# Optimization experiments

Measured on AMD Instinct MI355X. Metric: run time of the kernel, lower is better.

Reference implementation:

```python
"""Hybrid bidirectional encoder trunk: DEPTH post-norm (DeepNorm) layers.

Each layer:
  h = x @ W_in  (one combined projection, columns split among two head groups)
  group A: windowed grouped-query attention (+-128 tokens, per-head sink logit,
           T5 relative-position bias shared across layers), banded 128-blocks
  group B: 2-D neighbourhood attention over the token grid (row = t // GRID_W,
           col = t % GRID_W), clamped min(8,ROWS) x 16 window, gathered key rows,
           learned per-head 2-D relative-position bias
  y = concat(rmsnorm(A)*g_a, rmsnorm(B)*g_b) @ W_o
  x = LayerNorm(alpha*x + y)
  x = LayerNorm(alpha*x + PEER(x))   (product-key single-neuron experts)

Input  x: (BATCH, SEQ, D_MODEL) float32
Output   : (BATCH, SEQ, D_MODEL)
"""
import math
import jax, jax.numpy as jnp
from jax import lax

D_MODEL = 1024
BATCH = 8
SEQ = 4096
DEPTH = 4

MIX_WIDTH = D_MODEL
A_HEADS = 8
A_KV_HEADS = 2
A_GROUP = A_HEADS // A_KV_HEADS
B_HEADS = 8
HEAD_DIM = MIX_WIDTH // (A_HEADS + B_HEADS)
A_WIDTH = A_HEADS * HEAD_DIM
A_KV_WIDTH = A_KV_HEADS * HEAD_DIM
B_WIDTH = B_HEADS * HEAD_DIM
PROJ_WIDTH = A_WIDTH + 2 * A_KV_WIDTH + 3 * B_WIDTH
WINDOW = 128
BLOCK = 128
GRID_W = 64
NA_ROWS_MAX = 8
NA_COLS = 16
T5_BUCKETS = 32
T5_MAX_DIST = 128
PEER_HEADS = 8
PEER_N_KEYS = 128
PEER_N_EXPERTS = PEER_N_KEYS * PEER_N_KEYS
PEER_TOPK = 16
PEER_QDIM = 256
PEER_CHUNK = 128
ALPHA = (2 * DEPTH) ** 0.25
BETA = (8 * DEPTH) ** -0.25
LN_EPS = 1e-5
NEG = -1e30


def layer_norm(x, g, b):
    xf = x.astype(jnp.float32)
    mu = xf.mean(-1, keepdims=True)
    var = jnp.square(xf - mu).mean(-1, keepdims=True)
    return ((xf - mu) * lax.rsqrt(var + LN_EPS) * g + b).astype(x.dtype)


def rms_norm(x, g):
    xf = x.astype(jnp.float32)
    return (xf * lax.rsqrt(jnp.square(xf).mean(-1, keepdims=True) + LN_EPS) * g).astype(x.dtype)


def t5_bucket(rel):
    nb = T5_BUCKETS // 2
    max_exact = nb // 2
    ret = (rel > 0).astype(jnp.int32) * nb
    n = jnp.abs(rel).astype(jnp.int32)
    nf = jnp.maximum(n, 1).astype(jnp.float32)
    large = max_exact + (jnp.log(nf / max_exact) / math.log(T5_MAX_DIST / max_exact)
                         * (nb - max_exact)).astype(jnp.int32)
    large = jnp.minimum(large, nb - 1)
    return ret + jnp.where(n < max_exact, n, large)


def window_attention(q, k, v, sink, t5_table):
    b, t = q.shape[0], q.shape[1]
    nb = t // BLOCK
    pad = ((0, 0), (BLOCK, BLOCK), (0, 0), (0, 0))
    kp = jnp.pad(k, pad).reshape(b, nb + 2, BLOCK, A_KV_HEADS, HEAD_DIM)
    vp = jnp.pad(v, pad).reshape(b, nb + 2, BLOCK, A_KV_HEADS, HEAD_DIM)
    kw = jnp.concatenate([kp[:, :-2], kp[:, 1:-1], kp[:, 2:]], axis=2)
    vw = jnp.concatenate([vp[:, :-2], vp[:, 1:-1], vp[:, 2:]], axis=2)
    qb = q.reshape(b, nb, BLOCK, A_KV_HEADS, A_GROUP, HEAD_DIM)
    s = jnp.einsum('bnqkgd,bnskd->bnkgqs', qb, kw).astype(jnp.float32) * (HEAD_DIM ** -0.5)
    rel = (jnp.arange(3 * BLOCK)[None, :] - BLOCK) - jnp.arange(BLOCK)[:, None]
    bias = t5_table[t5_bucket(rel)].astype(jnp.float32)
    bias = bias.transpose(2, 0, 1).reshape(A_KV_HEADS, A_GROUP, BLOCK, 3 * BLOCK)
    key_pos = jnp.arange(nb)[:, None] * BLOCK + jnp.arange(3 * BLOCK)[None, :] - BLOCK
    in_range = (key_pos >= 0) & (key_pos < t)
    valid = (jnp.abs(rel) <= WINDOW)[None] & in_range[:, None, :]
    s = jnp.where(valid[None, :, None, None], s + bias, NEG)
    sk = sink.astype(jnp.float32).reshape(A_KV_HEADS, A_GROUP)[None, None, :, :, None, None]
    m = jnp.maximum(s.max(-1, keepdims=True), sk)
    e = jnp.exp(s - m)
    p = e / (e.sum(-1, keepdims=True) + jnp.exp(sk - m))
    o = jnp.einsum('bnkgqs,bnskd->bnqkgd', p.astype(v.dtype), vw)
    return o.reshape(b, t, A_WIDTH)


def neighbourhood_attention(q, k, v, rpb):
    b, t = q.shape[0], q.shape[1]
    rows = t // GRID_W
    kh = min(NA_ROWS_MAX, rows)
    qg = q.reshape(b, rows, GRID_W, B_HEADS, HEAD_DIM)
    kg = k.reshape(b, rows, GRID_W, B_HEADS, HEAD_DIM)
    vg = v.reshape(b, rows, GRID_W, B_HEADS, HEAD_DIM)
    r = jnp.arange(rows)
    row_start = jnp.clip(r - kh // 2, 0, rows - kh)
    key_rows = row_start[:, None] + jnp.arange(kh)[None, :]
    kr = kg[:, key_rows]
    vr = vg[:, key_rows]
    s = jnp.einsum('brqhd,brikhd->brhqik', qg, kr).astype(jnp.float32) * (HEAD_DIM ** -0.5)
    c = jnp.arange(GRID_W)
    col_start = jnp.clip(c - NA_COLS // 2, 0, GRID_W - NA_COLS)
    col_mask = (c[None, :] >= col_start[:, None]) & (c[None, :] < col_start[:, None] + NA_COLS)
    dr = key_rows - r[:, None] + (NA_ROWS_MAX - 1)
    dc = jnp.clip(c[None, :] - c[:, None], -(NA_COLS - 1), NA_COLS - 1) + (NA_COLS - 1)
    bias = rpb[:, dr[:, None, :, None], dc[None, :, None, :]].astype(jnp.float32)
    bias = bias.transpose(1, 0, 2, 3, 4)
    s = jnp.where(col_mask[:, None, :], s + bias[None], NEG)
    p = jax.nn.softmax(s.reshape(b, rows, B_HEADS, GRID_W, kh * GRID_W), axis=-1)
    p = p.reshape(b, rows, B_HEADS, GRID_W, kh, GRID_W).astype(v.dtype)
    o = jnp.einsum('brhqik,brikhd->brqhd', p, vr)
    return o.reshape(b, t, B_WIDTH)


def peer(x, w_q, sub_keys, u, v):
    b, t, d = x.shape
    n = b * t
    xf = x.reshape(n, d)
    q = (xf @ w_q).reshape(n, PEER_HEADS, 2, PEER_QDIM // 2)
    sc = jnp.einsum('nhpc,hpkc->nhpk', q, sub_keys).astype(jnp.float32)
    s_top, i_top = lax.top_k(sc, PEER_TOPK)
    cand = (s_top[:, :, 0, :, None] + s_top[:, :, 1, None, :]).reshape(n, PEER_HEADS, PEER_TOPK * PEER_TOPK)
    cand_idx = (i_top[:, :, 0, :, None] * PEER_N_KEYS + i_top[:, :, 1, None, :]).reshape(
        n, PEER_HEADS, PEER_TOPK * PEER_TOPK)
    fs, fpos = lax.top_k(cand, PEER_TOPK)
    eidx = jnp.take_along_axis(cand_idx, fpos, axis=-1)
    g = jax.nn.softmax(fs, axis=-1)
    nc = n // PEER_CHUNK

    def chunk_fn(args):
        xc, ec, gc = args
        h = jnp.einsum('cd,chkd->chk', xc, u[ec])
        a = (jax.nn.gelu(h.astype(jnp.float32), approximate=False) * gc).astype(xc.dtype)
        return jnp.einsum('chk,chkd->cd', a, v[ec])

    out = lax.map(chunk_fn, (xf.reshape(nc, PEER_CHUNK, d),
                             eidx.reshape(nc, PEER_CHUNK, PEER_HEADS, PEER_TOPK),
                             g.reshape(nc, PEER_CHUNK, PEER_HEADS, PEER_TOPK)))
    return out.reshape(b, t, d)


def setup_inputs(seed: int = 0) -> dict:
    key = jax.random.key(seed)
    ks = jax.random.split(key, 16)
    f32 = jnp.float32
    x = jax.random.normal(ks[0], (BATCH, SEQ, D_MODEL), f32)
    va0 = A_WIDTH + A_KV_WIDTH
    vb0 = A_WIDTH + 2 * A_KV_WIDTH + 2 * B_WIDTH
    col_scale = jnp.ones((PROJ_WIDTH,), f32).at[va0:va0 + A_KV_WIDTH].set(BETA).at[vb0:].set(BETA)
    w_in = jax.random.normal(ks[1], (DEPTH, D_MODEL, PROJ_WIDTH), f32) * (D_MODEL ** -0.5) * col_scale
    w_o = jax.random.normal(ks[2], (DEPTH, MIX_WIDTH, D_MODEL), f32) * (MIX_WIDTH ** -0.5) * BETA
    attn_sink = jax.random.normal(ks[3], (DEPTH, A_HEADS), f32) * 0.5
    na_rpb = jax.random.normal(ks[4], (DEPTH, B_HEADS, 2 * NA_ROWS_MAX - 1, 2 * NA_COLS - 1), f32) * 0.1
    t5_table = jax.random.normal(ks[5], (T5_BUCKETS, A_HEADS), f32) * 0.1
    gnorm_a = 1.0 + 0.02 * jax.random.normal(ks[6], (DEPTH, A_WIDTH), f32)
    gnorm_b = 1.0 + 0.02 * jax.random.normal(ks[7], (DEPTH, B_WIDTH), f32)
    ln1_g = 1.0 + 0.02 * jax.random.normal(ks[8], (DEPTH, D_MODEL), f32)
    ln1_b = 0.02 * jax.random.normal(ks[9], (DEPTH, D_MODEL), f32)
    ln2_g = 1.0 + 0.02 * jax.random.normal(ks[10], (DEPTH, D_MODEL), f32)
    ln2_b = 0.02 * jax.random.normal(ks[11], (DEPTH, D_MODEL), f32)
    peer_wq = jax.random.normal(ks[12], (DEPTH, D_MODEL, PEER_HEADS * PEER_QDIM), f32) * (D_MODEL ** -0.5)
    peer_keys = jax.random.normal(ks[13], (DEPTH, PEER_HEADS, 2, PEER_N_KEYS, PEER_QDIM // 2), f32) * (
        (PEER_QDIM // 2) ** -0.5)
    peer_u = jax.random.normal(ks[14], (DEPTH, PEER_N_EXPERTS, D_MODEL), f32) * (D_MODEL ** -0.5)
    peer_v = jax.random.normal(ks[15], (DEPTH, PEER_N_EXPERTS, D_MODEL), f32) * BETA * (PEER_HEADS ** -0.5)
    return {'x': x, 'w_in': w_in, 'w_o': w_o, 'attn_sink': attn_sink, 'na_rpb': na_rpb,
            't5_table': t5_table, 'gnorm_a': gnorm_a, 'gnorm_b': gnorm_b,
            'ln1_g': ln1_g, 'ln1_b': ln1_b, 'ln2_g': ln2_g, 'ln2_b': ln2_b,
            'peer_wq': peer_wq, 'peer_keys': peer_keys, 'peer_u': peer_u, 'peer_v': peer_v}


def reference(x, w_in, w_o, attn_sink, na_rpb, t5_table, gnorm_a, gnorm_b,
              ln1_g, ln1_b, ln2_g, ln2_b, peer_wq, peer_keys, peer_u, peer_v):
    b, t, _ = x.shape
    o1 = A_WIDTH
    o2 = o1 + A_KV_WIDTH
    o3 = o2 + A_KV_WIDTH
    o4 = o3 + B_WIDTH
    o5 = o4 + B_WIDTH
    for l in range(DEPTH):
        h = x @ w_in[l]
        qa = h[..., :o1].reshape(b, t, A_HEADS, HEAD_DIM)
        ka = h[..., o1:o2].reshape(b, t, A_KV_HEADS, HEAD_DIM)
        va = h[..., o2:o3].reshape(b, t, A_KV_HEADS, HEAD_DIM)
        qb = h[..., o3:o4].reshape(b, t, B_HEADS, HEAD_DIM)
        kb = h[..., o4:o5].reshape(b, t, B_HEADS, HEAD_DIM)
        vb = h[..., o5:].reshape(b, t, B_HEADS, HEAD_DIM)
        ya = window_attention(qa, ka, va, attn_sink[l], t5_table)
        yb = neighbourhood_attention(qb, kb, vb, na_rpb[l])
        mixed = jnp.concatenate([rms_norm(ya, gnorm_a[l]), rms_norm(yb, gnorm_b[l])], axis=-1) @ w_o[l]
        x = layer_norm(ALPHA * x + mixed, ln1_g[l], ln1_b[l])
        x = layer_norm(ALPHA * x + peer(x, peer_wq[l], peer_keys[l], peer_u[l], peer_v[l]), ln2_g[l], ln2_b[l])
    return x
```

## Files before the change

kernel.hip:

```cpp
#include <hip/hip_runtime.h>
#include <hip/hip_cooperative_groups.h>
#include <stdint.h>
#include <cstdio>
namespace cg = cooperative_groups;

typedef unsigned short bf16_t;
typedef short bf16x8 __attribute__((ext_vector_type(8)));
typedef float f32x4 __attribute__((ext_vector_type(4)));

constexpr int D = 1024, BATCH = 8, SEQ = 4096, DEPTH = 4, NTOK = BATCH * SEQ;
constexpr int HD = 64, PROJ = 2304;
constexpr int O1 = 512, O2 = 640, O3 = 768, O4 = 1280, O5 = 1792;
constexpr int PQ = 2048, NKEYS = 128, NEXP = 16384, TOPK = 16;
constexpr float LN_EPS = 1e-5f;
constexpr float NEGF = -1e30f;
constexpr float ALPHA = 1.6817928305074290f;

__device__ __forceinline__ bf16_t f2bf(float f) { unsigned u = __float_as_uint(f); return (bf16_t)((u + 0x7fffu + ((u >> 16) & 1u)) >> 16); }
__device__ __forceinline__ float bf2f(bf16_t h) { return __uint_as_float(((unsigned)h) << 16); }
__device__ __forceinline__ float wave_sum(float v) {
#pragma unroll
    for (int o = 1; o < 64; o <<= 1) v += __shfl_xor(v, o);
    return v;
}
__device__ __forceinline__ float wave_max(float v) {
#pragma unroll
    for (int o = 1; o < 64; o <<= 1) v = fmaxf(v, __shfl_xor(v, o));
    return v;
}


#define LAS __attribute__((address_space(3)))
typedef float f32x2 __attribute__((ext_vector_type(2)));
typedef unsigned u32x4 __attribute__((ext_vector_type(4)));
typedef unsigned u32x2 __attribute__((ext_vector_type(2)));
typedef float f32x16 __attribute__((ext_vector_type(16)));
constexpr float XS = 8.f, US = 64.f, VS = 16.f;
__device__ __forceinline__ unsigned pack4_fp8(f32x4 v, float sc) {
    v = v * sc;
#pragma unroll
    for (int i = 0; i < 4; ++i) v[i] = fminf(fmaxf(v[i], -448.f), 448.f);
    unsigned p = 0;
    p = __builtin_amdgcn_cvt_pk_fp8_f32(v[0], v[1], p, false);
    p = __builtin_amdgcn_cvt_pk_fp8_f32(v[2], v[3], p, true);
    return p;
}
constexpr int NTHREADS = 512, NWAVES = 8;
constexpr int LDS_BYTES = 147456;

struct Ctx { int tid, lane, wid, bid, G; unsigned char* lds; };
__device__ __forceinline__ Ctx make_ctx(unsigned char* lds) {
    Ctx c; int t = threadIdx.x; asm volatile("" : "+v"(t));
    c.tid = t; c.lane = t & 63; c.wid = __builtin_amdgcn_readfirstlane(t >> 6); c.bid = blockIdx.x; c.G = gridDim.x; c.lds = lds; return c;
}

__device__ __forceinline__ void transpose_item(const float* __restrict__ W, int K, int N, bf16_t* __restrict__ WT, float* scr, int item, int lane) {
    const int nblk = N / 32, kb = item / nblk, nb = item % nblk, k0 = 64 * kb, n0 = 32 * nb;
#pragma unroll 8
    for (int i = 0; i < 32; ++i) { const int kk = 2 * i + (lane >> 5); scr[kk * 33 + (lane & 31)] = W[(size_t)(k0 + kk) * N + n0 + (lane & 31)]; }
    __builtin_amdgcn_fence(__ATOMIC_RELEASE, "wavefront"); __builtin_amdgcn_wave_barrier(); __builtin_amdgcn_fence(__ATOMIC_ACQUIRE, "wavefront");
    const int c = lane & 7;
#pragma unroll
    for (int j = 0; j < 4; ++j) {
        const int n = (lane >> 3) + 8 * j; const float* sp = scr + (8 * c) * 33 + n;
        uint4 o;
        o.x = f2bf(sp[0 * 33]) | ((unsigned)f2bf(sp[1 * 33]) << 16); o.y = f2bf(sp[2 * 33]) | ((unsigned)f2bf(sp[3 * 33]) << 16);
        o.z = f2bf(sp[4 * 33]) | ((unsigned)f2bf(sp[5 * 33]) << 16); o.w = f2bf(sp[6 * 33]) | ((unsigned)f2bf(sp[7 * 33]) << 16);
        *(uint4*)(WT + (size_t)(n0 + n) * K + k0 + 8 * c) = o;
    }
    __builtin_amdgcn_fence(__ATOMIC_RELEASE, "wavefront"); __builtin_amdgcn_wave_barrier(); __builtin_amdgcn_fence(__ATOMIC_ACQUIRE, "wavefront");
}
__device__ __forceinline__ void phase_convert(const Ctx& c, const float* w_in, const float* w_o, const float* wq, const float* x, const float* pu, const float* pv,
                                              bf16_t* WinT, bf16_t* WoT, bf16_t* WqT, bf16_t* Xb, unsigned char* U8, unsigned char* V8, const float* keys, bf16_t* Kb) {
    float* scr = (float*)(c.lds + c.wid * 16384);
    const int gw = c.bid * NWAVES + c.wid, NGW = c.G * NWAVES;
    constexpr int I_IN = (D / 64) * (PROJ / 32), I_O = (D / 64) * (D / 32), I_Q = (D / 64) * (PQ / 32);
    constexpr int NIT = DEPTH * (I_IN + I_O + I_Q);
    for (int it = gw; it < NIT; it += NGW) {
        const int l = it / (I_IN + I_O + I_Q); int r = it % (I_IN + I_O + I_Q);
        if (r < I_IN) { transpose_item(w_in + (size_t)l * D * PROJ, D, PROJ, WinT + (size_t)l * PROJ * D, scr, r, c.lane); continue; } r -= I_IN;
        if (r < I_O) { transpose_item(w_o + (size_t)l * D * D, D, D, WoT + (size_t)l * D * D, scr, r, c.lane); continue; } r -= I_O;
        transpose_item(wq + (size_t)l * D * PQ, D, PQ, WqT + (size_t)l * PQ * D, scr, r, c.lane);
    }
    const size_t n4 = (size_t)NTOK * D / 4;
    for (size_t i = (size_t)c.bid * NTHREADS + c.tid; i < n4; i += (size_t)c.G * NTHREADS) {
        const f32x4 v = ((const f32x4*)x)[i];
        uint2 o; o.x = f2bf(v[0]) | ((unsigned)f2bf(v[1]) << 16); o.y = f2bf(v[2]) | ((unsigned)f2bf(v[3]) << 16);
        ((uint2*)Xb)[i] = o;
    }
    {
        const size_t k4 = (size_t)DEPTH * 8 * 2 * NKEYS * 128 / 4;
        for (size_t i = (size_t)c.bid * NTHREADS + c.tid; i < k4; i += (size_t)c.G * NTHREADS) {
            const f32x4 v = ((const f32x4*)keys)[i];
            uint2 o; o.x = f2bf(v[0]) | ((unsigned)f2bf(v[1]) << 16); o.y = f2bf(v[2]) | ((unsigned)f2bf(v[3]) << 16);
            ((uint2*)Kb)[i] = o;
        }
    }
    const size_t n32 = (size_t)DEPTH * NEXP * D / 32;
    for (size_t i = (size_t)c.bid * NTHREADS + c.tid; i < n32; i += (size_t)c.G * NTHREADS) {
        const f32x4* pa = (const f32x4*)pu + 8 * i; const f32x4* pb = (const f32x4*)pv + 8 * i;
        uint4 oa, ob0, ob1;
        unsigned wa[4];
#pragma unroll
        for (int k = 0; k < 4; ++k) {
            f32x4 a0 = pa[2 * k] * US, a1 = pa[2 * k + 1] * US;
#pragma unroll
            for (int e = 0; e < 4; ++e) { a0[e] = fminf(fmaxf(a0[e], -6.f), 6.f); a1[e] = fminf(fmaxf(a1[e], -6.f), 6.f); }
            unsigned p = 0;
            p = __builtin_amdgcn_cvt_scalef32_pk_fp4_f32(p, a0[0], a0[1], 1.0f, 0);
            p = __builtin_amdgcn_cvt_scalef32_pk_fp4_f32(p, a0[2], a0[3], 1.0f, 1);
            p = __builtin_amdgcn_cvt_scalef32_pk_fp4_f32(p, a1[0], a1[1], 1.0f, 2);
            p = __builtin_amdgcn_cvt_scalef32_pk_fp4_f32(p, a1[2], a1[3], 1.0f, 3);
            wa[k] = p;
        }
        oa.x = wa[0]; oa.y = wa[1]; oa.z = wa[2]; oa.w = wa[3];
        ob0.x = pack4_fp8(pb[0], VS); ob0.y = pack4_fp8(pb[1], VS); ob0.z = pack4_fp8(pb[2], VS); ob0.w = pack4_fp8(pb[3], VS);
        ob1.x = pack4_fp8(pb[4], VS); ob1.y = pack4_fp8(pb[5], VS); ob1.z = pack4_fp8(pb[6], VS); ob1.w = pack4_fp8(pb[7], VS);
        ((uint4*)U8)[i] = oa; ((uint4*)V8)[2 * i] = ob0; ((uint4*)V8)[2 * i + 1] = ob1;
    }
}


namespace pg8 {
#define PG8_LAS __attribute__((address_space(3)))
typedef unsigned short bf16_t;
typedef short bf16x8 __attribute__((ext_vector_type(8)));
typedef float f32x4 __attribute__((ext_vector_type(4)));
typedef unsigned u32x4 __attribute__((ext_vector_type(4)));
constexpr int BM = 256, BK = 64, HALF = 128, HTB = HALF * BK * 2  , STAGE_BYTES = 8 * HTB, NXCD = 8, WGM = 8;

__host__ __device__ __forceinline__ int lds_byte(int r, int c) { const int st = (r >> 4) * 2 + (c >> 5), rr = r & 15, cc = c & 31, ob = rr * 64 + cc * 2; return st * 1024 + (ob ^ (((ob >> 9) & 1) << 5)); }
__host__ __device__ __forceinline__ void stage_rc(int b, int& R, int& C) { const int st = b / 1024, sb = b % 1024, swz = sb ^ (((sb >> 9) & 1) << 5); R = (st >> 1) * 16 + swz / 64; C = (st & 1) * 32 + (swz % 64) / 2; }
__host__ __device__ __forceinline__ int perm32(int rho) { const int n = rho >> 4, i = rho & 15; return 8 * (i >> 2) + 4 * n + (i & 3); }

struct Unit { int pm, pn; };
struct Gemm { const bf16_t* A; const bf16_t* Bt; int M, N, K; };

struct StaticOrder {
    int nM, nN, nwg, G, c;
    __host__ __device__ void init(int M, int N, int G_, int c_) { nM = M / BM; nN = N / BM; nwg = nM * nN; G = G_; c = c_; }
    __host__ __device__ bool next(int i, Unit& u) const {
        const long L = (long)i * G + c; if (L >= nwg) return false;
        int wgid = (int)L; { const int q = nwg / NXCD, r = nwg % NXCD, xcd = wgid % NXCD, off = wgid / NXCD; wgid = (xcd < r ? xcd * (q + 1) : r * (q + 1) + (xcd - r) * q) + off; }
        const int nig = WGM * nN, gid = wgid / nig, fm = gid * WGM, gsz = (nM - fm) < WGM ? (nM - fm) : WGM;
        u.pm = fm + ((wgid % nig) % gsz); u.pn = (wgid % nig) / gsz; return true;
    }
    __device__ __forceinline__ void a_ready(const Unit&) const {}
    __device__ __forceinline__ void done(const Unit&) const {}
};

__device__ __forceinline__ unsigned cvt_pk_bf16(float lo, float hi) { unsigned r; asm volatile("v_cvt_pk_bf16_f32 %0, %1, %2" : "=v"(r) : "v"(lo), "v"(hi)); return r; }
typedef float f32x2 __attribute__((ext_vector_type(2)));
__device__ __forceinline__ f32x2 gelu_pk(f32x2 v) {
    const f32x2 av = __builtin_elementwise_abs(v), d = av * 0.2316418882f + 1.0f;
    f32x2 t; t.x = __builtin_amdgcn_rcpf(d.x); t.y = __builtin_amdgcn_rcpf(d.y);
    f32x2 q = t * 0.5307027145f + (-0.7265760135f); q = q * t + 0.7107068705f; q = q * t + (-0.142248368f); q = q * t + 0.127414796f; q = q * t;
    const f32x2 s = (v * v) * (-0.72134752044f);
    f32x2 e; e.x = __builtin_amdgcn_exp2f(s.x); e.y = __builtin_amdgcn_exp2f(s.y);
    const f32x2 m = v * (q * e), r = v - m;
    f32x2 o; o.x = v.x < 0.f ? m.x : r.x; o.y = v.y < 0.f ? m.y : r.y; return o;
}

template <int ACT  > struct EpiBf16 {
    static constexpr bool PERM = true, AFTER_DRAIN = false; static_assert(ACT == 0 || ACT == 1, "EpiBf16: ACT is 0 (none) or 1 (gelu_pk)");
    bf16_t* O; int ldc; const float* bias; int split_cols; size_t split_stride; float scale0;
    __device__ __forceinline__ void operator()(const f32x4 (&acc)[2][2][4][2], const Unit& u, int wr, int wc, int fr, int fq) const {
        const int row0 = u.pm * BM + wr * 64 + fr; int colt = u.pn * BM; bf16_t* base = O;
        float sc = 1.f; if (split_cols) { const int t = colt / split_cols; base += (size_t)t * split_stride; colt -= t * split_cols; if (t == 0) sc = scale0; }
        const int col0 = colt + wc * 32 + 8 * fq, bcol0 = u.pn * BM + wc * 32 + 8 * fq;
        f32x4 bv[2][2];
#pragma unroll
        for (int bj = 0; bj < 2; ++bj)
#pragma unroll
            for (int n = 0; n < 2; ++n) bv[bj][n] = bias ? *(const f32x4*)(bias + bcol0 + bj * HALF + 4 * n) : (f32x4){0.f, 0.f, 0.f, 0.f};
#pragma unroll
        for (int ai = 0; ai < 2; ++ai)
#pragma unroll
            for (int m = 0; m < 4; ++m) { bf16_t* rowp = base + (size_t)(row0 + ai * HALF + m * 16) * ldc + col0;
#pragma unroll
                for (int bj = 0; bj < 2; ++bj) { f32x4 v0 = acc[ai][bj][m][0] + bv[bj][0], v1 = acc[ai][bj][m][1] + bv[bj][1];
                    if (ACT == 1) { f32x2 a = gelu_pk((f32x2){v0[0], v0[1]}), b = gelu_pk((f32x2){v0[2], v0[3]}), c = gelu_pk((f32x2){v1[0], v1[1]}), d = gelu_pk((f32x2){v1[2], v1[3]});
                        v0 = (f32x4){a.x, a.y, b.x, b.y}; v1 = (f32x4){c.x, c.y, d.x, d.y}; }
                    v0 = v0 * sc; v1 = v1 * sc; u32x4 w; w.x = cvt_pk_bf16(v0[0], v0[1]); w.y = cvt_pk_bf16(v0[2], v0[3]); w.z = cvt_pk_bf16(v1[0], v1[1]); w.w = cvt_pk_bf16(v1[2], v1[3]);
                    *(u32x4*)(rowp + bj * HALF) = w; } }
    }
};

template <class Epi, class Sched, bool ALIGN_EPI = false, bool SP2 = false>
__device__ __forceinline__ void gemm_phase(PG8_LAS unsigned char* lds, const Gemm g, const Sched& S, const Epi& E) {
    int tid = threadIdx.x; asm volatile("" : "+v"(tid));
    const int wid = __builtin_amdgcn_readfirstlane(tid >> 6), lane = tid & 63, wr = wid >> 2, wc = wid & 3, fr = lane & 15, fq = lane >> 4;
    const int K = g.K, nt = K / BK;
    unsigned voffA[2], voffB[2];
#pragma unroll
    for (int i = 0; i < 2; ++i) { int R, C; stage_rc(tid * 16 + i * 8192, R, C); const int Rb = Epi::PERM ? ((R & ~31) + perm32(R & 31)) : R;
        voffA[i] = (unsigned)(R * K + C) * 2u; voffB[i] = (unsigned)(Rb * K + C) * 2u; }
    const size_t kstep = (size_t)(BK * 2);
    const size_t hstep = (size_t)HALF * K * 2;
    const size_t tstep = 2 * hstep;
    const unsigned ldsw = (unsigned)wid * 1024u;
    const int aoff = lds_byte(wr * 64 + fr, fq * 8), boff = lds_byte(wc * 32 + fr, fq * 8);
// ... 633 lines not shown
    const int lane = c.lane, r32 = lane & 31, hh = lane >> 5;
    for (int task = c.bid; task < 8 * (NTOK / 256); task += c.G) {
        const int h = task / (NTOK / 256), tb = task % (NTOK / 256);
        __syncthreads();
#pragma unroll
        for (int i = 0; i < 8; ++i) {
            const int ch = c.tid + NTHREADS * i, row = ch >> 4, cc = ch & 15;
            const u32x4 v = *(const u32x4*)(Kb + ((size_t)(h * 256 + row) * 128 + cc * 8));
            *(LAS u32x4*)(kl + row * 256 + ((cc ^ (row & 15)) << 4)) = v;
        }
        __syncthreads();
        const int tok = tb * 256 + c.wid * 32 + r32;
        float T0[16], T1[16];
#pragma unroll
        for (int p = 0; p < 2; ++p) {
            bf16x8 bq[8];
            const bf16_t* qrow = Qb + (size_t)tok * PQ + h * 256 + p * 128 + hh * 8;
#pragma unroll
            for (int ks = 0; ks < 8; ++ks) bq[ks] = *(const bf16x8*)(qrow + 16 * ks);
            f32x16 acc[4];
#pragma unroll
            for (int kt = 0; kt < 4; ++kt)
#pragma unroll
                for (int r = 0; r < 16; ++r) acc[kt][r] = 0.f;
#pragma unroll
            for (int ks = 0; ks < 8; ++ks) {
                const int swz = ((2 * ks + hh) ^ (r32 & 15)) << 4;
#pragma unroll
                for (int kt = 0; kt < 4; ++kt) {
                    const bf16x8 a = *(const LAS bf16x8*)(kl + (p * 128 + 32 * kt + r32) * 256 + swz);
                    acc[kt] = __builtin_amdgcn_mfma_f32_32x32x16_bf16(a, bq[ks], acc[kt], 0, 0, 0);
                }
            }
            float sc[4][16], loc[16], pr[16];
#pragma unroll
            for (int kt = 0; kt < 4; ++kt)
#pragma unroll
                for (int r = 0; r < 16; ++r) sc[kt][r] = acc[kt][r];
            tk_local_top16(sc, hh, loc);
#pragma unroll
            for (int i = 0; i < 16; ++i) pr[i] = __shfl_xor(loc[i], 32);
            top16_merge(loc, pr);
            if (hh == p) {
#pragma unroll
                for (int i = 0; i < 16; ++i) scr[r32 * 32 + p * 16 + i] = 127 - (int)(tk_f2u(loc[i]) & 127u);
            }
#pragma unroll
            for (int i = 0; i < 16; ++i) { if (p == 0) T0[i] = loc[i]; else T1[i] = loc[i]; }
        }
        float cv[32], F[16], pr[16];
        tk_candidates(T0, T1, hh, cv);
#pragma unroll
        for (int i = 0; i < 16; ++i) { F[i] = cv[i]; pr[i] = __shfl_xor(cv[i], 32); }
        top16_merge(F, pr);
        WAVE_LDS_SYNC();
        const float m = tk_u2f(tk_f2u(F[0]) & ~255u);
        float e[16], sum = 0.f;
#pragma unroll
        for (int i = 0; i < 16; ++i) { e[i] = __expf(tk_u2f(tk_f2u(F[i]) & ~255u) - m); sum += e[i]; }
        const float inv = 1.f / sum;
        int ids[8]; float gs[8];
#pragma unroll
        for (int r = 0; r < 8; ++r) {
            const float fv = hh ? F[8 + r] : F[r];
            const unsigned pos = 255u - (tk_f2u(fv) & 255u);
            ids[r] = scr[r32 * 32 + (int)(pos >> 4)] * NKEYS + scr[r32 * 32 + 16 + (int)(pos & 15u)];
            gs[r] = (hh ? e[8 + r] : e[r]) * inv;
        }
        int* ep = eidx + ((size_t)tok * 8 + h) * 16 + 8 * hh; float* gp = gate + ((size_t)tok * 8 + h) * 16 + 8 * hh;
        *(int4*)ep = make_int4(ids[0], ids[1], ids[2], ids[3]); *(int4*)(ep + 4) = make_int4(ids[4], ids[5], ids[6], ids[7]);
        *(f32x4*)gp = (f32x4){gs[0], gs[1], gs[2], gs[3]}; *(f32x4*)(gp + 4) = (f32x4){gs[4], gs[5], gs[6], gs[7]};
        WAVE_LDS_SYNC();
    }
}

__device__ __forceinline__ float gelu_erf(float v) {
    const float av = fabsf(v), t = __builtin_amdgcn_rcpf(av * 0.2316418882f + 1.0f);
    float qq = t * 0.5307027145f + (-0.7265760135f); qq = qq * t + 0.7107068705f; qq = qq * t + (-0.142248368f); qq = qq * t + 0.127414796f; qq = qq * t;
    const float e = __builtin_amdgcn_exp2f((v * v) * (-0.72134752044f));
    const float m = v * (qq * e);
    return v < 0.f ? m : v - m;
}
#define SB() __builtin_amdgcn_sched_barrier(0)
__device__ __forceinline__ void axpy_row(f32x2 (&acc)[8], const u32x4 w, const float a) {
    const f32x2 aa = {a, a};
#pragma unroll
    for (int k = 0; k < 4; ++k) {
        const f32x2 lo = __builtin_amdgcn_cvt_pk_f32_fp8(w[k], false), hi = __builtin_amdgcn_cvt_pk_f32_fp8(w[k], true);
        acc[2 * k] = __builtin_elementwise_fma(lo, aa, acc[2 * k]); acc[2 * k + 1] = __builtin_elementwise_fma(hi, aa, acc[2 * k + 1]);
    }
}
__device__ __forceinline__ void phase_gather(const Ctx& c, const float* __restrict__ x1, const unsigned char* __restrict__ X8, const int* __restrict__ eidx, const float* __restrict__ gate,
                                             const unsigned char* __restrict__ U4, const unsigned char* __restrict__ V8, const float* __restrict__ g, const float* __restrict__ bta,
                                             float* __restrict__ out, bf16_t* __restrict__ outb) {
    typedef int i32x8 __attribute__((ext_vector_type(8)));
    const int gw = c.bid * NWAVES + c.wid, NGW = c.G * NWAVES;
    LAS unsigned char* xl = (LAS unsigned char*)c.lds + c.wid * 2048;
    const int lane = c.lane, q = lane >> 4, l15 = lane & 15;
    const unsigned lo16 = (unsigned)lane * 16u;
    constexpr int UROW = D / 2;
    int tok = gw;
    if (tok >= NTOK) return;
    int ev0 = eidx[(size_t)tok * 128 + lane], ev1 = eidx[(size_t)tok * 128 + 64 + lane];
    int en0, en1;
    { const int t1 = (tok + NGW < NTOK) ? tok + NGW : tok; en0 = eidx[(size_t)t1 * 128 + lane]; en1 = eidx[(size_t)t1 * 128 + 64 + lane]; }
    *(LAS u32x4*)(xl + lane * 16) = *(const u32x4*)(X8 + (size_t)tok * D + lo16);
    u32x4 bU[8], bV0[8], bV1[8];
    {
        const unsigned char* ub = U4 + ((unsigned)__shfl(ev0, l15) * (unsigned)UROW + (unsigned)q * 16u);
#pragma unroll
        for (int t = 0; t < 8; ++t) bU[t] = *(const u32x4*)(ub + 64 * t);
        SB();
#pragma unroll
        for (int i = 0; i < 8; ++i) { const int e = __builtin_amdgcn_readlane(ev0, i); bV0[i] = *(const u32x4*)(V8 + (size_t)e * D + lo16); }
        SB();
    }
    int slot = 0;
#pragma unroll 1
    for (; tok < NTOK; tok += NGW, slot ^= 1) {
        const int tokn = (tok + NGW < NTOK) ? tok + NGW : tok, tok2 = (tok + 2 * NGW < NTOK) ? tok + 2 * NGW : tok;
        const int nn0 = eidx[(size_t)tok2 * 128 + lane], nn1 = eidx[(size_t)tok2 * 128 + 64 + lane];
        const u32x4 xn = *(const u32x4*)(X8 + (size_t)tokn * D + lo16);
        const LAS unsigned char* xc = xl + slot * 1024 + q * 16;
        f32x2 acc[8];
#pragma unroll
        for (int k = 0; k < 8; ++k) acc[k] = (f32x2){0.f, 0.f};
        SB();
#pragma unroll 1
        for (int h = 0; h < 8; ++h) {
            const int evh = (h < 4) ? ev0 : ev1, lb = (h & 3) * 16;
            const bool last = (h == 7);
            const int evn = last ? en0 : ((h + 1 < 4) ? ev0 : ev1), lbn = last ? 0 : ((h + 1) & 3) * 16;
            const f32x4 gq = *(const f32x4*)(gate + (size_t)tok * 128 + h * 16 + 4 * q);
            SB();
#pragma unroll
            for (int i = 0; i < 8; ++i) { const int e = __builtin_amdgcn_readlane(evh, lb + 8 + i); bV1[i] = *(const u32x4*)(V8 + (size_t)e * D + lo16); }
            SB();
            f32x4 h4 = {0.f, 0.f, 0.f, 0.f};
#pragma unroll
            for (int t = 0; t < 8; ++t) {
                const u32x4 x0 = *(const LAS u32x4*)(xc + 128 * t), x1v = *(const LAS u32x4*)(xc + 128 * t + 64);
                const i32x8 av = {(int)bU[t][0], (int)bU[t][1], (int)bU[t][2], (int)bU[t][3], 0, 0, 0, 0};
                const i32x8 bv = {(int)x0[0], (int)x0[1], (int)x0[2], (int)x0[3], (int)x1v[0], (int)x1v[1], (int)x1v[2], (int)x1v[3]};
                h4 = __builtin_amdgcn_mfma_scale_f32_16x16x128_f8f6f4(av, bv, h4, 4, 0, 0, 0, 0, 0);
                if ((t & 1) == 1) SB();
            }
            int a4[4];
#pragma unroll
            for (int r = 0; r < 4; ++r) a4[r] = __builtin_bit_cast(int, gelu_erf(h4[r] * (1.f / (XS * US))) * gq[r] * (1.f / VS));
            SB();
            {
                const unsigned char* ubn = U4 + ((unsigned)__shfl(evn, lbn + l15) * (unsigned)UROW + (unsigned)q * 16u);
#pragma unroll
                for (int t = 0; t < 8; ++t) bU[t] = *(const u32x4*)(ubn + 64 * t);
            }
            SB();
#pragma unroll
            for (int i = 0; i < 8; ++i) { axpy_row(acc, bV0[i], __builtin_bit_cast(float, __builtin_amdgcn_readlane(a4[i & 3], 16 * (i >> 2)))); if (i & 1) SB(); }
#pragma unroll
            for (int i = 0; i < 8; ++i) { const int e = __builtin_amdgcn_readlane(evn, lbn + i); bV0[i] = *(const u32x4*)(V8 + (size_t)e * D + lo16); }
            SB();
#pragma unroll
            for (int i = 0; i < 8; ++i) { axpy_row(acc, bV1[i], __builtin_bit_cast(float, __builtin_amdgcn_readlane(a4[i & 3], 32 + 16 * (i >> 2)))); if (i & 1) SB(); }
        }
        *(LAS u32x4*)(xl + (slot ^ 1) * 1024 + lane * 16) = xn;
        const f32x4* xr = (const f32x4*)(x1 + (size_t)tok * D) + 4 * lane;
        float sm = 0.f;
#pragma unroll
        for (int w = 0; w < 4; ++w) { const f32x4 xv = xr[w];
            acc[2 * w][0] += ALPHA * xv[0]; acc[2 * w][1] += ALPHA * xv[1]; acc[2 * w + 1][0] += ALPHA * xv[2]; acc[2 * w + 1][1] += ALPHA * xv[3];
            sm += (acc[2 * w][0] + acc[2 * w][1]) + (acc[2 * w + 1][0] + acc[2 * w + 1][1]); }
        const float mean = wave_sum(sm) * (1.f / D); float s2 = 0.f;
#pragma unroll
        for (int k = 0; k < 8; ++k) { acc[k] = acc[k] - mean; s2 += acc[k][0] * acc[k][0] + acc[k][1] * acc[k][1]; }
        const float rstd = rsqrtf(wave_sum(s2) * (1.f / D) + LN_EPS);
#pragma unroll
        for (int w = 0; w < 4; ++w) {
            const f32x4 gg = ((const f32x4*)g)[4 * lane + w], be = ((const f32x4*)bta)[4 * lane + w];
            f32x4 o;
            o[0] = acc[2 * w][0] * rstd * gg[0] + be[0]; o[1] = acc[2 * w][1] * rstd * gg[1] + be[1];
            o[2] = acc[2 * w + 1][0] * rstd * gg[2] + be[2]; o[3] = acc[2 * w + 1][1] * rstd * gg[3] + be[3];
            ((f32x4*)(out + (size_t)tok * D))[4 * lane + w] = o;
            uint2 ob; ob.x = f2bf(o[0]) | ((unsigned)f2bf(o[1]) << 16); ob.y = f2bf(o[2]) | ((unsigned)f2bf(o[3]) << 16);
            ((uint2*)(outb + (size_t)tok * D))[4 * lane + w] = ob;
        }
        ev0 = en0; ev1 = en1; en0 = nn0; en1 = nn1;
        SB();
    }
}


#define GAS __attribute__((address_space(1)))
#define XB_TMO      128
#define XB_XCNT(j)  (256  + 64 * (j))
#define XB_XSUB(j)  (1280 + 64 * (j))
#define XB_XGEN(j)  (2304 + 64 * (j))
#define XB_TOP      3328
#define XB_TOPGEN   3392
#define XCD_BAR_WORDS 3456
#define XB_SPIN_CAP (1u << 18)

__device__ __forceinline__ unsigned xb_ld(unsigned* p)              { return __hip_atomic_load(p, __ATOMIC_RELAXED, __HIP_MEMORY_SCOPE_AGENT); }
__device__ __forceinline__ unsigned xb_add(unsigned* p, unsigned v) { return __hip_atomic_fetch_add(p, v, __ATOMIC_RELAXED, __HIP_MEMORY_SCOPE_AGENT); }
__device__ __forceinline__ unsigned xb_xcc_id() { return (unsigned)__builtin_amdgcn_s_getreg((3 << 11) | 20) & 0xFu; }
#define XB_SPIN(cond, bar) do { unsigned _sp = 0; while (cond) { __builtin_amdgcn_s_sleep(1); \
    if ((++_sp & 255u) == 0u) { if (xb_ld(&(bar)[XB_TMO])) break; if (_sp > XB_SPIN_CAP) { atomicAdd(&(bar)[XB_TMO], 1u); break; } } } } while (0)

struct XcdBarrier {
    unsigned* bar; unsigned x;
    volatile LAS unsigned* st;
};

__device__ __forceinline__ XcdBarrier xcd_barrier_post(unsigned* bar, volatile LAS unsigned* st) {
    XcdBarrier b; b.bar = bar; b.x = xb_xcc_id(); b.st = st;
    if (threadIdx.x == 0) (void)xb_add(&bar[XB_XCNT(b.x)], 1u);
    return b;
}
__device__ __forceinline__ void xcd_barrier_complete(unsigned* bar, unsigned x, unsigned& nloc, unsigned& nx) {
    const unsigned G = gridDim.x * gridDim.y * gridDim.z;
    unsigned sum, cnt, mine, sp = 0u;
    for (;;) {
        sum = 0u; cnt = 0u; mine = 0u;
#pragma unroll
        for (unsigned j = 0; j < 16; ++j) { const unsigned c = xb_ld(&bar[XB_XCNT(j)]); sum += c; cnt += (c > 0u) ? 1u : 0u; mine = (j == x) ? c : mine; }
        if (sum == G) break;
        __builtin_amdgcn_s_sleep(1);
        if ((++sp & 255u) == 0u) { if (xb_ld(&bar[XB_TMO])) break; if (sp > XB_SPIN_CAP) { atomicAdd(&bar[XB_TMO], 1u); break; } }
    }
    nloc = mine > 0u ? mine : 1u; nx = cnt > 0u ? cnt : 1u;
}

__device__ __forceinline__ void xcd_barrier(const XcdBarrier& b) {
    asm volatile("s_waitcnt vmcnt(0)" ::: "memory");
    __syncthreads();
    if (threadIdx.x == 0) {
        unsigned* bar = b.bar;
        __builtin_amdgcn_s_waitcnt(0);
        unsigned nloc = b.st[0], nx = b.st[1];
        if (nloc == 0u) { xcd_barrier_complete(bar, b.x, nloc, nx); b.st[0] = nloc; b.st[1] = nx; }
        const unsigned old = xb_add(&bar[XB_XSUB(b.x)], 1u);
        const unsigned gen = old / nloc;
        if (old + 1u == (gen + 1u) * nloc) {
            __builtin_amdgcn_fence(__ATOMIC_RELEASE, "agent");
            asm volatile("s_waitcnt vmcnt(0)" ::: "memory");
            const unsigned og = xb_add(&bar[XB_TOP], 1u);
            const unsigned tg = og / nx;
            if (og + 1u == (tg + 1u) * nx) xb_add(&bar[XB_TOPGEN], 1u);
            else XB_SPIN(xb_ld(&bar[XB_TOPGEN]) == tg, bar);
            __builtin_amdgcn_fence(__ATOMIC_ACQUIRE, "agent");
            xb_add(&bar[XB_XGEN(b.x)], 1u);
            asm volatile("s_waitcnt vmcnt(0)" ::: "memory");
        } else {
            XB_SPIN(xb_ld(&bar[XB_XGEN(b.x)]) == gen, bar);
            __builtin_amdgcn_fence(__ATOMIC_ACQUIRE, "agent");
            asm volatile("s_waitcnt vmcnt(0)" ::: "memory");
        }
    }
    __syncthreads();
}

constexpr size_t MiB = 1u << 20;
constexpr size_t WS_WIN = 0;
constexpr size_t WS_WO = 20 * MiB;
constexpr size_t WS_WQ = 28 * MiB;
constexpr size_t WS_XB = 48 * MiB;
constexpr size_t WS_XA = 112 * MiB;
constexpr size_t WS_X1 = 240 * MiB;
constexpr size_t WS_H = 368 * MiB;
constexpr size_t WS_Y = 512 * MiB;
constexpr size_t WS_Z = 576 * MiB;
constexpr size_t WS_QP = 368 * MiB;
constexpr size_t WS_KB = 44 * MiB;
constexpr size_t WS_EI = 704 * MiB;
constexpr size_t WS_GT = 720 * MiB;
constexpr size_t WS_U8 = 736 * MiB;
constexpr size_t WS_V8 = 800 * MiB;
constexpr size_t WS_X8 = 864 * MiB;
constexpr size_t WS_CTL = 896 * MiB;
constexpr size_t CTL_BYTES = 16384;
constexpr size_t WS_END = 897 * MiB;

struct Params { const float* in[16]; float* out; unsigned char* ws; };

__global__ void __launch_bounds__(NTHREADS, 2) mega_fwd(Params P) {
    extern __shared__ __attribute__((aligned(16))) unsigned char lds[];
    cg::grid_group grid = cg::this_grid();
    const float* x = P.in[0]; const float* w_in = P.in[1]; const float* w_o = P.in[2]; const float* sink = P.in[3]; const float* rpb = P.in[4]; const float* t5 = P.in[5];
    const float* ga = P.in[6]; const float* gb = P.in[7]; const float* l1g = P.in[8]; const float* l1b = P.in[9]; const float* l2g = P.in[10]; const float* l2b = P.in[11];
    const float* wq = P.in[12]; const float* keys = P.in[13]; const float* pu = P.in[14]; const float* pv = P.in[15];
    unsigned char* ws = P.ws;
    bf16_t* WinT = (bf16_t*)(ws + WS_WIN); bf16_t* WoT = (bf16_t*)(ws + WS_WO); bf16_t* WqT = (bf16_t*)(ws + WS_WQ);
    bf16_t* Xb = (bf16_t*)(ws + WS_XB); float* XA = (float*)(ws + WS_XA); float* X1 = (float*)(ws + WS_X1);
    bf16_t* H = (bf16_t*)(ws + WS_H); bf16_t* Y = (bf16_t*)(ws + WS_Y); float* Z = (float*)(ws + WS_Z); bf16_t* Qb = (bf16_t*)(ws + WS_QP); bf16_t* Kb = (bf16_t*)(ws + WS_KB);
    int* EI = (int*)(ws + WS_EI); float* GT = (float*)(ws + WS_GT);
    unsigned char* U8 = ws + WS_U8; unsigned char* V8 = ws + WS_V8; unsigned char* X8 = ws + WS_X8;

    volatile LAS unsigned* MISC = (volatile LAS unsigned*)((LAS unsigned char*)lds + (LDS_BYTES - 256));
    if (threadIdx.x < 4) MISC[threadIdx.x] = 0u;
    __syncthreads();
    const XcdBarrier bar = xcd_barrier_post((unsigned*)(ws + WS_CTL), MISC);
#define GRID_BAR() xcd_barrier(bar)
    phase_convert(make_ctx(lds), w_in, w_o, wq, x, pu, pv, WinT, WoT, WqT, Xb, U8, V8, keys, Kb);
    grid.sync();
#pragma unroll 1
    for (int l = 0; l < DEPTH; ++l) {
        const float* xin = (l == 0) ? x : XA;
        float* xout = (l == DEPTH - 1) ? P.out : XA;
        phase_gemm<pg8::EpiBf16<0>, true>(lds, Xb, WinT + (size_t)l * PROJ * D, PROJ, pg8::EpiBf16<0>{H, PROJ, nullptr, 0, 0, 1.f});
        GRID_BAR();
        phase_attn(make_ctx(lds), H, sink + l * 8, t5, rpb + (size_t)l * 8 * 15 * 31, Z);
        GRID_BAR();
        phase_rmsnorm(make_ctx(lds), Z, ga + l * 512, gb + l * 512, Y);
        GRID_BAR();
        phase_gemm<EpiZf32, true>(lds, Y, WoT + (size_t)l * D * D, D, EpiZf32{xin, Z});
        GRID_BAR();
        phase_ln(make_ctx(lds), Z, l1g + l * D, l1b + l * D, X1, Xb, X8);
        GRID_BAR();
        phase_gemm<pg8::EpiBf16<0>, true>(lds, Xb, WqT + (size_t)l * PQ * D, PQ, pg8::EpiBf16<0>{Qb, PQ, nullptr, 0, 0, 1.f});
        GRID_BAR();
        phase_topk(make_ctx(lds), Qb, Kb + (size_t)l * 8 * 2 * NKEYS * 128, EI, GT);
        GRID_BAR();
        phase_gather(make_ctx(lds), X1, X8, EI, GT, U8 + (size_t)l * NEXP * (D / 2), V8 + (size_t)l * NEXP * D, l2g + l * D, l2b + l * D, xout, Xb);
        if (l < DEPTH - 1) GRID_BAR();
    }
}

extern "C" void kernel_launch(void* const* d_in, const int* in_sizes, int n_in, void* d_out, int out_size, void* d_ws, size_t ws_size, hipStream_t stream) {
    static int grid = 0;
    if (grid == 0) {
        if (n_in != 16 || ws_size < WS_END || out_size != NTOK * D) { fprintf(stderr, "kernel_launch: unexpected shapes\n"); grid = -1; return; }
        int dev = 0, cus = 0, per_cu = 0;
        hipGetDevice(&dev);
        hipDeviceGetAttribute(&cus, hipDeviceAttributeMultiprocessorCount, dev);
        hipFuncSetAttribute((const void*)mega_fwd, hipFuncAttributeMaxDynamicSharedMemorySize, LDS_BYTES);
        hipOccupancyMaxActiveBlocksPerMultiprocessor(&per_cu, (const void*)mega_fwd, NTHREADS, LDS_BYTES);
        if (per_cu < 1) { fprintf(stderr, "kernel_launch: occupancy query says %d blocks/CU\n", per_cu); grid = -1; return; }
        grid = cus;
    }
    if (grid < 0) return;
    if (hipMemsetAsync((char*)d_ws + WS_CTL, 0, CTL_BYTES, stream) != hipSuccess) { fprintf(stderr, "kernel_launch: memset of the barrier words failed\n"); return; }
    Params P{};
    for (int i = 0; i < 16; ++i) P.in[i] = (const float*)d_in[i];
    P.out = (float*)d_out; P.ws = (unsigned char*)d_ws;
    void* args[] = {&P};
    hipError_t e = hipLaunchCooperativeKernel((const void*)mega_fwd, dim3(grid), dim3(NTHREADS), args, LDS_BYTES, stream);
    if (e != hipSuccess) fprintf(stderr, "cooperative launch failed: %s (grid %d)\n", hipGetErrorString(e), grid);
}
```

Baseline: 6.605 ms.

## Quantize PEER value experts to FP4 and split gather rows across half-waves

The PEER value matrix V is now packed to FP4 instead of FP8, halving its storage and the bytes gathered per expert row. In the gather phase each half-wave loads a different expert's 512-byte row, doubling the per-lane accumulators. The two halves are combined with a cross-half shuffle before the residual LayerNorm. Gate values are now preloaded into registers and broadcast by shuffle instead of reloaded each head, and the head loop is fully unrolled. FP4 values lose accuracy relative to FP8, and the extra shuffles and registers could hurt occupancy.

```diff
diff --git a/kernel.hip b/kernel.hip
--- a/kernel.hip
+++ b/kernel.hip
@@ -99,24 +99,26 @@
     const size_t n32 = (size_t)DEPTH * NEXP * D / 32;
     for (size_t i = (size_t)c.bid * NTHREADS + c.tid; i < n32; i += (size_t)c.G * NTHREADS) {
         const f32x4* pa = (const f32x4*)pu + 8 * i; const f32x4* pb = (const f32x4*)pv + 8 * i;
-        uint4 oa, ob0, ob1;
-        unsigned wa[4];
+        unsigned wa[4], wb[4];
 #pragma unroll
         for (int k = 0; k < 4; ++k) {
-            f32x4 a0 = pa[2 * k] * US, a1 = pa[2 * k + 1] * US;
-#pragma unroll
-            for (int e = 0; e < 4; ++e) { a0[e] = fminf(fmaxf(a0[e], -6.f), 6.f); a1[e] = fminf(fmaxf(a1[e], -6.f), 6.f); }
-            unsigned p = 0;
+            f32x4 a0 = pa[2 * k] * US, a1 = pa[2 * k + 1] * US, b0 = pb[2 * k] * VS, b1 = pb[2 * k + 1] * VS;
+#pragma unroll
+            for (int e = 0; e < 4; ++e) { a0[e] = fminf(fmaxf(a0[e], -6.f), 6.f); a1[e] = fminf(fmaxf(a1[e], -6.f), 6.f); b0[e] = fminf(fmaxf(b0[e], -6.f), 6.f); b1[e] = fminf(fmaxf(b1[e], -6.f), 6.f); }
+            unsigned p = 0, r = 0;
             p = __builtin_amdgcn_cvt_scalef32_pk_fp4_f32(p, a0[0], a0[1], 1.0f, 0);
             p = __builtin_amdgcn_cvt_scalef32_pk_fp4_f32(p, a0[2], a0[3], 1.0f, 1);
             p = __builtin_amdgcn_cvt_scalef32_pk_fp4_f32(p, a1[0], a1[1], 1.0f, 2);
             p = __builtin_amdgcn_cvt_scalef32_pk_fp4_f32(p, a1[2], a1[3], 1.0f, 3);
-            wa[k] = p;
-        }
-        oa.x = wa[0]; oa.y = wa[1]; oa.z = wa[2]; oa.w = wa[3];
-        ob0.x = pack4_fp8(pb[0], VS); ob0.y = pack4_fp8(pb[1], VS); ob0.z = pack4_fp8(pb[2], VS); ob0.w = pack4_fp8(pb[3], VS);
-        ob1.x = pack4_fp8(pb[4], VS); ob1.y = pack4_fp8(pb[5], VS); ob1.z = pack4_fp8(pb[6], VS); ob1.w = pack4_fp8(pb[7], VS);
-        ((uint4*)U8)[i] = oa; ((uint4*)V8)[2 * i] = ob0; ((uint4*)V8)[2 * i + 1] = ob1;
+            r = __builtin_amdgcn_cvt_scalef32_pk_fp4_f32(r, b0[0], b0[1], 1.0f, 0);
+            r = __builtin_amdgcn_cvt_scalef32_pk_fp4_f32(r, b0[2], b0[3], 1.0f, 1);
+            r = __builtin_amdgcn_cvt_scalef32_pk_fp4_f32(r, b1[0], b1[1], 1.0f, 2);
+            r = __builtin_amdgcn_cvt_scalef32_pk_fp4_f32(r, b1[2], b1[3], 1.0f, 3);
+            wa[k] = p; wb[k] = r;
+        }
+        uint4 oa, ob;
+        oa.x = wa[0]; oa.y = wa[1]; oa.z = wa[2]; oa.w = wa[3]; ob.x = wb[0]; ob.y = wb[1]; ob.z = wb[2]; ob.w = wb[3];
+        ((uint4*)U8)[i] = oa; ((uint4*)V8)[i] = ob;
     }
 }
 
@@ -916,59 +918,71 @@
     return v < 0.f ? m : v - m;
 }
 #define SB() __builtin_amdgcn_sched_barrier(0)
-__device__ __forceinline__ void axpy_row(f32x2 (&acc)[8], const u32x4 w, const float a) {
+__device__ __forceinline__ void axpy_row4(f32x2 (&acc)[16], const u32x4 w, const float a) {
     const f32x2 aa = {a, a};
 #pragma unroll
     for (int k = 0; k < 4; ++k) {
-        const f32x2 lo = __builtin_amdgcn_cvt_pk_f32_fp8(w[k], false), hi = __builtin_amdgcn_cvt_pk_f32_fp8(w[k], true);
-        acc[2 * k] = __builtin_elementwise_fma(lo, aa, acc[2 * k]); acc[2 * k + 1] = __builtin_elementwise_fma(hi, aa, acc[2 * k + 1]);
+        {
+            const float sc = __builtin_bit_cast(float, 0x3F80007Fu);
+            acc[4 * k + 0] = __builtin_elementwise_fma(__builtin_amdgcn_cvt_scalef32_pk_f32_fp4(w[k], sc, 0), aa, acc[4 * k + 0]);
+            acc[4 * k + 1] = __builtin_elementwise_fma(__builtin_amdgcn_cvt_scalef32_pk_f32_fp4(w[k], sc, 1), aa, acc[4 * k + 1]);
+            acc[4 * k + 2] = __builtin_elementwise_fma(__builtin_amdgcn_cvt_scalef32_pk_f32_fp4(w[k], sc, 2), aa, acc[4 * k + 2]);
+            acc[4 * k + 3] = __builtin_elementwise_fma(__builtin_amdgcn_cvt_scalef32_pk_f32_fp4(w[k], sc, 3), aa, acc[4 * k + 3]);
+        }
     }
 }
 __device__ __forceinline__ void phase_gather(const Ctx& c, const float* __restrict__ x1, const unsigned char* __restrict__ X8, const int* __restrict__ eidx, const float* __restrict__ gate,
-                                             const unsigned char* __restrict__ U4, const unsigned char* __restrict__ V8, const float* __restrict__ g, const float* __restrict__ bta,
+                                             const unsigned char* __restrict__ U4, const unsigned char* __restrict__ V4, const float* __restrict__ g, const float* __restrict__ bta,
                                              float* __restrict__ out, bf16_t* __restrict__ outb) {
     typedef int i32x8 __attribute__((ext_vector_type(8)));
     const int gw = c.bid * NWAVES + c.wid, NGW = c.G * NWAVES;
     LAS unsigned char* xl = (LAS unsigned char*)c.lds + c.wid * 2048;
-    const int lane = c.lane, q = lane >> 4, l15 = lane & 15;
-    const unsigned lo16 = (unsigned)lane * 16u;
+    const int lane = c.lane, q = lane >> 4, l15 = lane & 15, r32 = lane & 31, hh = lane >> 5;
+    const unsigned lo16 = (unsigned)lane * 16u, vo16 = (unsigned)r32 * 16u;
     constexpr int UROW = D / 2;
     int tok = gw;
     if (tok >= NTOK) return;
     int ev0 = eidx[(size_t)tok * 128 + lane], ev1 = eidx[(size_t)tok * 128 + 64 + lane];
-    int en0, en1;
-    { const int t1 = (tok + NGW < NTOK) ? tok + NGW : tok; en0 = eidx[(size_t)t1 * 128 + lane]; en1 = eidx[(size_t)t1 * 128 + 64 + lane]; }
+    float gv0 = gate[(size_t)tok * 128 + lane], gv1 = gate[(size_t)tok * 128 + 64 + lane];
+    int en0, en1; float gn0, gn1;
+    { const int t1 = (tok + NGW < NTOK) ? tok + NGW : tok; en0 = eidx[(size_t)t1 * 128 + lane]; en1 = eidx[(size_t)t1 * 128 + 64 + lane];
+      gn0 = gate[(size_t)t1 * 128 + lane]; gn1 = gate[(size_t)t1 * 128 + 64 + lane]; }
     *(LAS u32x4*)(xl + lane * 16) = *(const u32x4*)(X8 + (size_t)tok * D + lo16);
-    u32x4 bU[8], bV0[8], bV1[8];
+    u32x4 bU[8], bV0[4], bV1[4];
+#define V_ISSUE(buf, evsrc, base) do { _Pragma("unroll") for (int k_ = 0; k_ < 4; ++k_) { \
+        const int ea_ = __builtin_amdgcn_readlane(evsrc, (base) + 2 * k_), eb_ = __builtin_amdgcn_readlane(evsrc, (base) + 2 * k_ + 1); \
+        buf[k_] = *(const u32x4*)(V4 + ((unsigned)(hh ? eb_ : ea_) * (unsigned)UROW + vo16)); } } while (0)
+#define V_COMPUTE(buf, ibase) do { _Pragma("unroll") for (int k_ = 0; k_ < 4; ++k_) { \
+        const int ia_ = (ibase) + 2 * k_, ib_ = ia_ + 1; \
+        const int aa_ = __builtin_amdgcn_readlane(a4[ia_ & 3], 16 * (ia_ >> 2)), ab_ = __builtin_amdgcn_readlane(a4[ib_ & 3], 16 * (ib_ >> 2)); \
+        axpy_row4(acc, buf[k_], __builtin_bit_cast(float, hh ? ab_ : aa_)); SB(); } } while (0)
     {
         const unsigned char* ub = U4 + ((unsigned)__shfl(ev0, l15) * (unsigned)UROW + (unsigned)q * 16u);
 #pragma unroll
         for (int t = 0; t < 8; ++t) bU[t] = *(const u32x4*)(ub + 64 * t);
         SB();
-#pragma unroll
-        for (int i = 0; i < 8; ++i) { const int e = __builtin_amdgcn_readlane(ev0, i); bV0[i] = *(const u32x4*)(V8 + (size_t)e * D + lo16); }
+        V_ISSUE(bV0, ev0, 0);
         SB();
     }
     int slot = 0;
 #pragma unroll 1
     for (; tok < NTOK; tok += NGW, slot ^= 1) {
-        const int tokn = (tok + NGW < NTOK) ? tok + NGW : tok, tok2 = (tok + 2 * NGW < NTOK) ? tok + 2 * NGW : tok;
-        const int nn0 = eidx[(size_t)tok2 * 128 + lane], nn1 = eidx[(size_t)tok2 * 128 + 64 + lane];
-        const u32x4 xn = *(const u32x4*)(X8 + (size_t)tokn * D + lo16);
         const LAS unsigned char* xc = xl + slot * 1024 + q * 16;
-        f32x2 acc[8];
-#pragma unroll
-        for (int k = 0; k < 8; ++k) acc[k] = (f32x2){0.f, 0.f};
+        f32x2 acc[16];
+#pragma unroll
+        for (int k = 0; k < 16; ++k) acc[k] = (f32x2){0.f, 0.f};
         SB();
-#pragma unroll 1
+#pragma unroll
         for (int h = 0; h < 8; ++h) {
             const int evh = (h < 4) ? ev0 : ev1, lb = (h & 3) * 16;
             const bool last = (h == 7);
             const int evn = last ? en0 : ((h + 1 < 4) ? ev0 : ev1), lbn = last ? 0 : ((h + 1) & 3) * 16;
-            const f32x4 gq = *(const f32x4*)(gate + (size_t)tok * 128 + h * 16 + 4 * q);
+            const float gvh = (h < 4) ? gv0 : gv1;
+            float gq[4];
+#pragma unroll
+            for (int r = 0; r < 4; ++r) gq[r] = __shfl(gvh, lb + 4 * q + r);
             SB();
-#pragma unroll
-            for (int i = 0; i < 8; ++i) { const int e = __builtin_amdgcn_readlane(evh, lb + 8 + i); bV1[i] = *(const u32x4*)(V8 + (size_t)e * D + lo16); }
+            V_ISSUE(bV1, evh, lb + 8);
             SB();
             f32x4 h4 = {0.f, 0.f, 0.f, 0.f};
 #pragma unroll
@@ -989,40 +1003,51 @@
                 for (int t = 0; t < 8; ++t) bU[t] = *(const u32x4*)(ubn + 64 * t);
             }
             SB();
-#pragma unroll
-            for (int i = 0; i < 8; ++i) { axpy_row(acc, bV0[i], __builtin_bit_cast(float, __builtin_amdgcn_readlane(a4[i & 3], 16 * (i >> 2)))); if (i & 1) SB(); }
-#pragma unroll
-            for (int i = 0; i < 8; ++i) { const int e = __builtin_amdgcn_readlane(evn, lbn + i); bV0[i] = *(const u32x4*)(V8 + (size_t)e * D + lo16); }
+            V_COMPUTE(bV0, 0);
+            V_ISSUE(bV0, evn, lbn);
             SB();
-#pragma unroll
-            for (int i = 0; i < 8; ++i) { axpy_row(acc, bV1[i], __builtin_bit_cast(float, __builtin_amdgcn_readlane(a4[i & 3], 32 + 16 * (i >> 2)))); if (i & 1) SB(); }
+            V_COMPUTE(bV1, 8);
+        }
+        const int tokn = (tok + NGW < NTOK) ? tok + NGW : tok, tok2 = (tok + 2 * NGW < NTOK) ? tok + 2 * NGW : tok;
+        const int nn0 = eidx[(size_t)tok2 * 128 + lane], nn1 = eidx[(size_t)tok2 * 128 + 64 + lane];
+        const float ng0 = gate[(size_t)tok2 * 128 + lane], ng1 = gate[(size_t)tok2 * 128 + 64 + lane];
+        const u32x4 xn = *(const u32x4*)(X8 + (size_t)tokn * D + lo16);
+        float z[16];
+#pragma unroll
+        for (int k = 0; k < 8; ++k)
+#pragma unroll
+            for (int e = 0; e < 2; ++e) {
+                const float send = hh ? acc[k][e] : acc[8 + k][e], own = hh ? acc[8 + k][e] : acc[k][e];
+                z[2 * k + e] = own + __shfl_xor(send, 32);
+            }
+        const int f4 = 8 * r32 + 4 * hh;
+        const f32x4* xr = (const f32x4*)(x1 + (size_t)tok * D) + f4;
+        float sm = 0.f;
+#pragma unroll
+        for (int w = 0; w < 4; ++w) { const f32x4 xv = xr[w];
+#pragma unroll
+            for (int e = 0; e < 4; ++e) { z[4 * w + e] += ALPHA * xv[e]; sm += z[4 * w + e]; } }
+        const float mean = wave_sum(sm) * (1.f / D); float s2 = 0.f;
+#pragma unroll
+        for (int k = 0; k < 16; ++k) { z[k] -= mean; s2 += z[k] * z[k]; }
+        const float rstd = rsqrtf(wave_sum(s2) * (1.f / D) + LN_EPS);
+#pragma unroll
+        for (int w = 0; w < 4; ++w) {
+            const f32x4 gg = ((const f32x4*)g)[f4 + w], be = ((const f32x4*)bta)[f4 + w];
+            f32x4 o;
+#pragma unroll
+            for (int e = 0; e < 4; ++e) o[e] = z[4 * w + e] * rstd * gg[e] + be[e];
+            ((f32x4*)(out + (size_t)tok * D))[f4 + w] = o;
+            uint2 ob; ob.x = f2bf(o[0]) | ((unsigned)f2bf(o[1]) << 16); ob.y = f2bf(o[2]) | ((unsigned)f2bf(o[3]) << 16);
+            ((uint2*)(outb + (size_t)tok * D))[f4 + w] = ob;
         }
         *(LAS u32x4*)(xl + (slot ^ 1) * 1024 + lane * 16) = xn;
-        const f32x4* xr = (const f32x4*)(x1 + (size_t)tok * D) + 4 * lane;
-        float sm = 0.f;
-#pragma unroll
-        for (int w = 0; w < 4; ++w) { const f32x4 xv = xr[w];
-            acc[2 * w][0] += ALPHA * xv[0]; acc[2 * w][1] += ALPHA * xv[1]; acc[2 * w + 1][0] += ALPHA * xv[2]; acc[2 * w + 1][1] += ALPHA * xv[3];
-            sm += (acc[2 * w][0] + acc[2 * w][1]) + (acc[2 * w + 1][0] + acc[2 * w + 1][1]); }
-        const float mean = wave_sum(sm) * (1.f / D); float s2 = 0.f;
-#pragma unroll
-        for (int k = 0; k < 8; ++k) { acc[k] = acc[k] - mean; s2 += acc[k][0] * acc[k][0] + acc[k][1] * acc[k][1]; }
-        const float rstd = rsqrtf(wave_sum(s2) * (1.f / D) + LN_EPS);
-#pragma unroll
-        for (int w = 0; w < 4; ++w) {
-            const f32x4 gg = ((const f32x4*)g)[4 * lane + w], be = ((const f32x4*)bta)[4 * lane + w];
-            f32x4 o;
-            o[0] = acc[2 * w][0] * rstd * gg[0] + be[0]; o[1] = acc[2 * w][1] * rstd * gg[1] + be[1];
-            o[2] = acc[2 * w + 1][0] * rstd * gg[2] + be[2]; o[3] = acc[2 * w + 1][1] * rstd * gg[3] + be[3];
-            ((f32x4*)(out + (size_t)tok * D))[4 * lane + w] = o;
-            uint2 ob; ob.x = f2bf(o[0]) | ((unsigned)f2bf(o[1]) << 16); ob.y = f2bf(o[2]) | ((unsigned)f2bf(o[3]) << 16);
-            ((uint2*)(outb + (size_t)tok * D))[4 * lane + w] = ob;
-        }
-        ev0 = en0; ev1 = en1; en0 = nn0; en1 = nn1;
+        ev0 = en0; ev1 = en1; en0 = nn0; en1 = nn1; gv0 = gn0; gv1 = gn1; gn0 = ng0; gn1 = ng1;
         SB();
     }
-}
-
+#undef V_ISSUE
+#undef V_COMPUTE
+}
 
 #define GAS __attribute__((address_space(1)))
 #define XB_TMO      128
@@ -1154,7 +1179,7 @@
         GRID_BAR();
         phase_topk(make_ctx(lds), Qb, Kb + (size_t)l * 8 * 2 * NKEYS * 128, EI, GT);
         GRID_BAR();
-        phase_gather(make_ctx(lds), X1, X8, EI, GT, U8 + (size_t)l * NEXP * (D / 2), V8 + (size_t)l * NEXP * D, l2g + l * D, l2b + l * D, xout, Xb);
+        phase_gather(make_ctx(lds), X1, X8, EI, GT, U8 + (size_t)l * NEXP * (D / 2), V8 + (size_t)l * NEXP * (D / 2), l2g + l * D, l2b + l * D, xout, Xb);
         if (l < DEPTH - 1) GRID_BAR();
     }
 }
```

Measured after the change: 5.649 ms. 1.17x faster.
